# Optimization experiments

Measured on AMD Instinct MI355X. Metric: run time of the kernel, lower is better.

The kernel has to match this reference:

```python
"""Two layers of a conditioned hybrid decoder trunk (post-norm with DeepNorm residual scaling).

Inputs:  x (BATCH, SEQ, D_MODEL) residual stream, c (BATCH, D_MODEL) per-sequence
conditioning vector, plus per-layer parameters stacked on a leading DEPTH axis.
Output:  (BATCH, SEQ, D_MODEL).

Each layer = [hybrid token-mixing sub-layer] then [squared-ReLU MLP sub-layer], each as
  x <- LayerNorm(ALPHA * x + gate(c) * sublayer(x * (1 + scale(c)) + shift(c))).
The token-mixing sub-layer runs three causal mixers in parallel off ONE combined input
projection: RWKV-7 time mixing (8 heads x 64), a Conformer convolution module (512 ch,
width-31 causal depthwise conv) and a multi-scale causal pooling mixer (4 groups x 128,
windows 2/4/8/16). Each branch is projected to D_MODEL, the three are merged by
per-channel sigmoid gates computed from the same input, then one output projection.
"""
import jax
import jax.numpy as jnp
from jax import lax

D_MODEL = 1024
BATCH = 8
SEQ = 8192
DEPTH = 2

RW_HEADS = 8
RW_HEAD = 64
RW = RW_HEADS * RW_HEAD
RW_LORA_W = 64
RW_LORA_A = 64
RW_LORA_G = 128
RW_LORA_V = 32
RW_GN_EPS = 64e-5
CV = 512
CONV_WIDTH = 31
POOL_WINDOWS = (2, 4, 8, 16)
N_POOL = len(POOL_WINDOWS)
PW = 512
PG = PW // N_POOL
N_BRANCH = 3
D_FF = 4 * D_MODEL
N_ADA = 6
LN_EPS = 1e-5
ALPHA = (2 * DEPTH) ** 0.25
BETA = (8 * DEPTH) ** -0.25

RW_SHIFT = 3 * RW + RW_LORA_W + RW_LORA_A + RW_LORA_G
CV_OFF = RW_SHIFT
PL_OFF = CV_OFF + 2 * CV
GT_OFF = PL_OFF + PW
C_MAIN = GT_OFF + N_BRANCH * D_MODEL


def _layernorm(x, g, b, eps=LN_EPS):
    xf = x.astype(jnp.float32)
    mu = xf.mean(-1, keepdims=True)
    var = jnp.square(xf - mu).mean(-1, keepdims=True)
    y = (xf - mu) * lax.rsqrt(var + eps)
    return (y * g.astype(jnp.float32) + b.astype(jnp.float32)).astype(x.dtype)


def _token_shift(z, mu):
    """RWKV token shift on projected columns: z_t + mu * (z_{t-1} - z_t), z_{-1} = 0."""
    prev = jnp.pad(z[:, :-1], ((0, 0), (1, 0), (0, 0)))
    return z + (prev - z) * mu


def _rwkv7_recurrence(r, w, k, v, a, b):
    """All inputs (B,S,H,N) float32. State S (B,H,N_v,N_k):
    S_t = S_{t-1} diag(w_t) + (S_{t-1} a_t) b_t^T + v_t k_t^T ;  y_t = S_t r_t."""
    Bn, S, H, N = r.shape

    def step(state, inp):
        r_t, w_t, k_t, v_t, a_t, b_t = inp
        sa = jnp.einsum('bhvk,bhk->bhv', state, a_t)
        state = (state * w_t[:, :, None, :] + sa[..., None] * b_t[:, :, None, :]
                 + v_t[..., None] * k_t[:, :, None, :])
        y_t = jnp.einsum('bhvk,bhk->bhv', state, r_t)
        return state, y_t

    s0 = jnp.zeros((Bn, H, N, N), jnp.float32)
    xs = tuple(jnp.moveaxis(t, 1, 0) for t in (r, w, k, v, a, b))
    _, y = lax.scan(step, s0, xs)
    return jnp.moveaxis(y, 0, 1)


def _rwkv7_branch(z, lv, v_first, w0, w2, a0, a2, g2, v0, v2, k_k, k_a, r_k, gn_g, gn_b, w_o):
    """z: token-shifted RWKV columns (B,S,RW_SHIFT); lv: value-residual LoRA input or None."""
    Bn, S, _ = z.shape
    f32 = jnp.float32
    r, k, v, lw, la, lg = jnp.split(
        z, [RW, 2 * RW, 3 * RW, 3 * RW + RW_LORA_W, 3 * RW + RW_LORA_W + RW_LORA_A], axis=-1)
    w_log = -jax.nn.softplus(-(w0 + jnp.tanh(lw) @ w2).astype(f32)) - 0.5
    decay = jnp.exp(-jnp.exp(w_log))
    a = jax.nn.sigmoid(a0 + la @ a2)
    g = jax.nn.sigmoid(lg) @ g2
    if v_first is None:
        v_first = v
    else:
        v = v + (v_first - v) * jax.nn.sigmoid(v0 + lv @ v2)

    def heads(t):
        return t.astype(f32).reshape(Bn, S, RW_HEADS, RW_HEAD)

    kk = heads(k * k_k)
    kk = kk / jnp.maximum(jnp.sqrt(jnp.sum(kk * kk, -1, keepdims=True)), 1e-12)
    a_h = heads(a)
    k_h = heads(k * (1 + (a - 1) * k_a))
    r_h = heads(r)
    v_h = heads(v)
    y = _rwkv7_recurrence(r_h, decay.reshape(Bn, S, RW_HEADS, RW_HEAD), k_h, v_h, -kk, kk * a_h)
    mu = y.mean(-1, keepdims=True)
    var = jnp.square(y - mu).mean(-1, keepdims=True)
    y = (y - mu) * lax.rsqrt(var + RW_GN_EPS)
    y = y.reshape(Bn, S, RW) * gn_g.astype(f32) + gn_b.astype(f32)
    bonus = jnp.sum(r_h * k_h * r_k.astype(f32), -1, keepdims=True) * v_h
    y = (y + bonus.reshape(Bn, S, RW)).astype(z.dtype) * g
    return y @ w_o, v_first


def _conv_branch(u, conv_w, conv_b, ln_g, ln_b, w_o):
    """Conformer convolution module: GLU -> causal depthwise conv -> LN -> swish -> pointwise."""
    val, gate = jnp.split(u, 2, axis=-1)
    h = val * jax.nn.sigmoid(gate)
    h = lax.conv_general_dilated(
        h, conv_w[:, None, :], window_strides=(1,),
        padding=((CONV_WIDTH - 1, 0),),
        dimension_numbers=('NWC', 'WIO', 'NWC'),
        feature_group_count=CV) + conv_b
    h = jax.nn.silu(_layernorm(h, ln_g, ln_b))
    return h @ w_o


def _pool_branch(p, lin_w, scale, w_o):
    """Causal multi-scale pooling: per group, trailing-window mean minus token, group linear map."""
    Bn, S, _ = p.shape
    pf = p.astype(jnp.float32)
    cs = jnp.cumsum(pf, axis=1)
    t1 = jnp.arange(1, S + 1, dtype=jnp.float32)[None, :, None]
    outs = []
    for gi, win in enumerate(POOL_WINDOWS):
        sl = slice(gi * PG, (gi + 1) * PG)
        csg = cs[..., sl]
        lower = jnp.pad(csg[:, :S - win], ((0, 0), (win, 0), (0, 0)))
        mean = (csg - lower) / jnp.minimum(t1, float(win))
        outs.append(mean - pf[..., sl])
    pooled = jnp.stack(outs, axis=2).astype(p.dtype)
    mixed = jnp.einsum('bsgc,gcd->bsgd', pooled, lin_w).reshape(Bn, S, PW)
    return (mixed * scale) @ w_o


def setup_inputs(seed: int = 0) -> dict:
    key = jax.random.key(seed)
    ks = iter(jax.random.split(key, 40))
    f32 = jnp.float32

    def nrm(shape, s):
        return jax.random.normal(next(ks), shape, f32) * s

    def unif(shape, lo, hi):
        return jax.random.uniform(next(ks), shape, f32, lo, hi)

    L, D, Lv = DEPTH, D_MODEL, DEPTH - 1
    return {
        "x": nrm((BATCH, SEQ, D), 1.0),
        "c": nrm((BATCH, D), 1.0),
        "ada_w": nrm((L, D, N_ADA * D), 0.5 * D ** -0.5),
        "ada_b": nrm((L, N_ADA * D), 0.02),
        "w_in": nrm((L, D, C_MAIN), D ** -0.5),
        "w_in_vres": nrm((Lv, D, RW_LORA_V), D ** -0.5),
        "shift_mu": unif((L, RW_SHIFT), 0.0, 1.0),
        "shift_mu_vres": unif((Lv, RW_LORA_V), 0.0, 1.0),
        "rw_w0": unif((L, RW), -5.0, -1.0),
        "rw_w2": nrm((L, RW_LORA_W, RW), 0.5 * RW_LORA_W ** -0.5),
        "rw_a0": nrm((L, RW), 0.1),
        "rw_a2": nrm((L, RW_LORA_A, RW), 0.5 * RW_LORA_A ** -0.5),
        "rw_g2": nrm((L, RW_LORA_G, RW), RW_LORA_G ** -0.5),
        "rw_v0": 1.0 + nrm((Lv, RW), 0.1),
        "rw_v2": nrm((Lv, RW_LORA_V, RW), 0.5 * RW_LORA_V ** -0.5),
        "rw_kk": 0.85 + nrm((L, RW), 0.05),
        "rw_ka": 1.0 + nrm((L, RW), 0.05),
        "rw_rk": nrm((L, RW_HEADS, RW_HEAD), 0.1),
        "rw_gn_g": 1.0 + nrm((L, RW), 0.05),
        "rw_gn_b": nrm((L, RW), 0.02),
        "rw_wo": nrm((L, RW, D), BETA * RW ** -0.5),
        "cv_w": nrm((L, CONV_WIDTH, CV), CONV_WIDTH ** -0.5),
        "cv_b": nrm((L, CV), 0.02),
        "cv_ln_g": 1.0 + nrm((L, CV), 0.05),
        "cv_ln_b": nrm((L, CV), 0.02),
        "cv_wo": nrm((L, CV, D), BETA * CV ** -0.5),
        "pl_w": nrm((L, N_POOL, PG, PG), PG ** -0.5),
        "pl_scale": 1.0 + nrm((L, PW), 0.1),
        "pl_wo": nrm((L, PW, D), BETA * PW ** -0.5),
        "w_out": nrm((L, D, D), BETA * D ** -0.5),
        "ln_m_g": 1.0 + nrm((L, D), 0.05),
        "ln_m_b": nrm((L, D), 0.02),
        "mlp_w1": nrm((L, D, D_FF), BETA * D ** -0.5),
        "mlp_w2": nrm((L, D_FF, D), BETA * D_FF ** -0.5),
        "ln_f_g": 1.0 + nrm((L, D), 0.05),
        "ln_f_b": nrm((L, D), 0.02),
    }


def reference(x, c, ada_w, ada_b, w_in, w_in_vres, shift_mu, shift_mu_vres,
              rw_w0, rw_w2, rw_a0, rw_a2, rw_g2, rw_v0, rw_v2, rw_kk, rw_ka, rw_rk,
              rw_gn_g, rw_gn_b, rw_wo, cv_w, cv_b, cv_ln_g, cv_ln_b, cv_wo,
              pl_w, pl_scale, pl_wo, w_out, ln_m_g, ln_m_b, mlp_w1, mlp_w2,
              ln_f_g, ln_f_b):
    Bn, S, D = x.shape
    cond = jax.nn.silu(c)
    v_first = None
    for l in range(DEPTH):
        ada = (cond @ ada_w[l] + ada_b[l])[:, None, :]
        sh_m, sc_m, gt_m, sh_f, sc_f, gt_f = jnp.split(ada, N_ADA, axis=-1)

        h = x * (1 + sc_m) + sh_m
        if l == 0:
            proj = h @ w_in[l]
            lv = None
        else:
            proj = h @ jnp.concatenate([w_in[l], w_in_vres[l - 1]], axis=1)
            lv = _token_shift(proj[..., C_MAIN:], shift_mu_vres[l - 1])
        z = _token_shift(proj[..., :RW_SHIFT], shift_mu[l])
        u = proj[..., CV_OFF:PL_OFF]
        p = proj[..., PL_OFF:GT_OFF]
        gates = jax.nn.sigmoid(proj[..., GT_OFF:C_MAIN]).reshape(Bn, S, N_BRANCH, D)

        y_rw, v_first = _rwkv7_branch(
            z, lv, v_first, rw_w0[l], rw_w2[l], rw_a0[l], rw_a2[l], rw_g2[l],
            rw_v0[l - 1] if l > 0 else None, rw_v2[l - 1] if l > 0 else None,
            rw_kk[l], rw_ka[l], rw_rk[l], rw_gn_g[l], rw_gn_b[l], rw_wo[l])
        y_cv = _conv_branch(u, cv_w[l], cv_b[l], cv_ln_g[l], cv_ln_b[l], cv_wo[l])
        y_pl = _pool_branch(p, pl_w[l], pl_scale[l], pl_wo[l])
        merged = gates[:, :, 0] * y_rw + gates[:, :, 1] * y_cv + gates[:, :, 2] * y_pl
        x = _layernorm(ALPHA * x + gt_m * (merged @ w_out[l]), ln_m_g[l], ln_m_b[l])

        h = x * (1 + sc_f) + sh_f
        y_ff = jnp.square(jax.nn.relu(h @ mlp_w1[l])) @ mlp_w2[l]
        x = _layernorm(ALPHA * x + gt_f * y_ff, ln_f_g[l], ln_f_b[l])
    return x
```

## Files before the change

kernel.hip:

```cpp
#include <hip/hip_runtime.h>
#include <hip/hip_cooperative_groups.h>
#include <cstdio>
#include <cstdint>
namespace cg = cooperative_groups;
__device__ __forceinline__ int opq_tid() { int t = threadIdx.x; asm volatile("" : "+v"(t)); return t; }
__device__ __forceinline__ int opq_bid() { int t = blockIdx.x; asm volatile("" : "+s"(t)); return t; }
__device__ __forceinline__ int opq_gdim() { int t = gridDim.x; asm volatile("" : "+s"(t)); return t; }
#ifndef DUPM
#define DUPM 0
#endif
#ifndef PHM
#define PHM 0x7fff
#endif
namespace pg8 {
#define PG8_LAS __attribute__((address_space(3)))
typedef unsigned short bf16_t;
typedef short bf16x8 __attribute__((ext_vector_type(8)));
typedef float f32x4 __attribute__((ext_vector_type(4)));
typedef unsigned u32x4 __attribute__((ext_vector_type(4)));
constexpr int BM = 256, BK = 64, HALF = 128, HTB = HALF * BK * 2  , STAGE_BYTES = 8 * HTB, NXCD = 8, WGM = 8;

__host__ __device__ __forceinline__ int lds_byte(int r, int c) { const int st = (r >> 4) * 2 + (c >> 5), rr = r & 15, cc = c & 31, ob = rr * 64 + cc * 2; return st * 1024 + (ob ^ (((ob >> 9) & 1) << 5)); }
__host__ __device__ __forceinline__ void stage_rc(int b, int& R, int& C) { const int st = b / 1024, sb = b % 1024, swz = sb ^ (((sb >> 9) & 1) << 5); R = (st >> 1) * 16 + swz / 64; C = (st & 1) * 32 + (swz % 64) / 2; }
__host__ __device__ __forceinline__ int perm32(int rho) { const int n = rho >> 4, i = rho & 15; return 8 * (i >> 2) + 4 * n + (i & 3); }

struct Unit { int pm, pn; };
struct Gemm { const bf16_t* A; const bf16_t* A1; const bf16_t* A2; int segt; const bf16_t* Bt; int M, N, K;
    __device__ __forceinline__ const bf16_t* a_of(int pn) const { return segt == 0 ? A : (pn < segt ? A : (pn < 2 * segt ? A1 : A2)); } };

struct StaticOrder {
    int nM, nN, nwg, G, c;
    __host__ __device__ void init(int M, int N, int G_, int c_) { nM = M / BM; nN = N / BM; nwg = nM * nN; G = G_; c = c_; }
    __host__ __device__ bool next(int i, Unit& u) const {
        const long L = (long)i * G + c; if (L >= nwg) return false;
        int wgid = (int)L; { const int q = nwg / NXCD, r = nwg % NXCD, xcd = wgid % NXCD, off = wgid / NXCD; wgid = (xcd < r ? xcd * (q + 1) : r * (q + 1) + (xcd - r) * q) + off; }
        const int nig = WGM * nN, gid = wgid / nig, fm = gid * WGM, gsz = (nM - fm) < WGM ? (nM - fm) : WGM;
        u.pm = fm + ((wgid % nig) % gsz); u.pn = (wgid % nig) / gsz; return true;
    }
    __device__ __forceinline__ void a_ready(const Unit&) const {}
    __device__ __forceinline__ void done(const Unit&) const {}
};
__device__ __forceinline__ unsigned cvt_pk_bf16(float lo, float hi) { unsigned r; asm volatile("v_cvt_pk_bf16_f32 %0, %1, %2" : "=v"(r) : "v"(lo), "v"(hi)); return r; }
template <class Epi, class Sched, bool ALIGN_EPI = false, bool SP2 = false>
__device__ __forceinline__ void gemm_phase(PG8_LAS unsigned char* lds, const Gemm g, const Sched& S, const Epi& E) {
    const int tid = opq_tid(), wid = __builtin_amdgcn_readfirstlane(tid >> 6), lane = tid & 63, wr = wid >> 2, wc = wid & 3, fr = lane & 15, fq = lane >> 4;
    const int K = g.K, nt = K / BK;
    unsigned voffA[2], voffB[2];
#pragma unroll
    for (int i = 0; i < 2; ++i) { int R, C; stage_rc(tid * 16 + i * 8192, R, C); const int Rb = Epi::PERM ? ((R & ~31) + perm32(R & 31)) : R;
        voffA[i] = (unsigned)(R * K + C) * 2u; voffB[i] = (unsigned)(Rb * K + C) * 2u; }
    const size_t kstep = (size_t)(BK * 2);
    const size_t hstep = (size_t)HALF * K * 2;
    const size_t tstep = 2 * hstep;
    const unsigned ldsw = (unsigned)wid * 1024u;
    const int aoff = lds_byte(wr * 64 + fr, fq * 8), boff = lds_byte(wc * 32 + fr, fq * 8);
#define PG8_SA(b, h) (((b) * 2 + (h)) * HTB)
#define PG8_SB(b, h) ((4 + (b) * 2 + (h)) * HTB)
#define PG8_STAGE(bufoff, gbase, voff) do { _Pragma("unroll") for (int _i = 0; _i < 2; ++_i) \
        __builtin_amdgcn_global_load_lds((const unsigned*)((const char*)(gbase) + (voff)[_i]), (PG8_LAS unsigned*)(lds + (bufoff) + ldsw + _i * 8192), 16, 0, 0); } while (0)
#define PG8_LDA(dst, b, h) do { _Pragma("unroll") for (int m = 0; m < 4; ++m) _Pragma("unroll") for (int k = 0; k < 2; ++k) dst[m][k] = *(const PG8_LAS bf16x8*)(lds + PG8_SA(b, h) + aoff + m * 2048 + k * 1024); } while (0)
#define PG8_LDB(dst, b, h) do { _Pragma("unroll") for (int n = 0; n < 2; ++n) _Pragma("unroll") for (int k = 0; k < 2; ++k) dst[n][k] = *(const PG8_LAS bf16x8*)(lds + PG8_SB(b, h) + boff + n * 2048 + k * 1024); } while (0)
#define PG8_MMA(ai, bj, At, Bt) do { __builtin_amdgcn_s_setprio(1); _Pragma("unroll") for (int m = 0; m < 4; ++m) _Pragma("unroll") for (int n = 0; n < 2; ++n) _Pragma("unroll") for (int k = 0; k < 2; ++k) \
        acc[ai][bj][m][n] = __builtin_amdgcn_mfma_f32_16x16x32_bf16(Bt[n][k], At[m][k], acc[ai][bj][m][n], 0, 0, 0); __builtin_amdgcn_s_setprio(0); } while (0)
#define PG8_WAIT_V(n) asm volatile("s_waitcnt vmcnt(" #n ")" ::: "memory")
#define PG8_WAIT_L(n) asm volatile("s_waitcnt lgkmcnt(" #n ")" ::: "memory")
#define PG8_BAR __builtin_amdgcn_s_barrier()
#define PG8_SCHED __builtin_amdgcn_sched_barrier(0)
    Unit cur, nxt; int ui = 0;
    if (!S.next(0, cur)) return;
    f32x4 acc[2][2][4][2];
#pragma unroll
    for (int a = 0; a < 2; ++a)
#pragma unroll
        for (int b = 0; b < 2; ++b)
#pragma unroll
            for (int m = 0; m < 4; ++m)
#pragma unroll
                for (int n = 0; n < 2; ++n) acc[a][b][m][n] = (f32x4){0.f, 0.f, 0.f, 0.f};
    bf16x8 At[4][2], B0[2][2], B1[2][2];
    const char* cA = (const char*)g.a_of(cur.pn) + (size_t)cur.pm * tstep; const char* cB = (const char*)g.Bt + (size_t)cur.pn * tstep;
    S.a_ready(cur);
    if constexpr (SP2) {
        PG8_STAGE(PG8_SB(0, 0), cB, voffB); PG8_STAGE(PG8_SB(0, 1), cB + hstep, voffB); PG8_STAGE(PG8_SA(0, 0), cA, voffA); PG8_STAGE(PG8_SA(0, 1), cA + hstep, voffA);
        if (wr == 1) PG8_BAR;
        PG8_WAIT_V(2); PG8_BAR;
        PG8_STAGE(PG8_SB(1, 0), cB + kstep, voffB); PG8_STAGE(PG8_SA(1, 0), cA + kstep, voffA); PG8_STAGE(PG8_SB(1, 1), cB + hstep + kstep, voffB);
        PG8_WAIT_V(6); PG8_BAR;
    } else {
        PG8_STAGE(PG8_SB(0, 0), cB, voffB); PG8_STAGE(PG8_SA(0, 0), cA, voffA); PG8_STAGE(PG8_SB(0, 1), cB + hstep, voffB); PG8_STAGE(PG8_SA(0, 1), cA + hstep, voffA);
        if (wr == 1) PG8_BAR;
        PG8_WAIT_V(4); PG8_BAR;
        PG8_STAGE(PG8_SB(1, 0), cB + kstep, voffB); PG8_STAGE(PG8_SA(1, 0), cA + kstep, voffA); PG8_STAGE(PG8_SB(1, 1), cB + hstep + kstep, voffB);
        PG8_WAIT_V(6); PG8_BAR;
    }
    for (;;) {
        const bool has_next = S.next(ui + 1, nxt);
        const char* nA = has_next ? (const char*)g.a_of(nxt.pn) + (size_t)nxt.pm * tstep : cA; const char* nB = has_next ? (const char*)g.Bt + (size_t)nxt.pn * tstep : cB;
        for (int t = 0; t < nt; t += 2) {
            const bool last = (t == nt - 2);
            const char* a1 = cA + (size_t)(t + 1) * kstep;
            const char* a2 = last ? nA : cA + (size_t)(t + 2) * kstep; const char* b2 = last ? nB : cB + (size_t)(t + 2) * kstep;
            const char* a3 = a2 + kstep; const char* b3 = b2 + kstep;
            if (last && has_next) S.a_ready(nxt);
            if constexpr (SP2) {
            PG8_LDB(B0, 0, 0); PG8_LDB(B1, 0, 1); PG8_SCHED; PG8_LDA(At, 0, 0); PG8_STAGE(PG8_SA(1, 1), a1 + hstep, voffA);
            PG8_WAIT_V(8); PG8_WAIT_L(0); PG8_BAR; PG8_MMA(0, 0, At, B0); PG8_MMA(0, 1, At, B1); PG8_BAR; PG8_SCHED;
            PG8_LDA(At, 0, 1); PG8_STAGE(PG8_SB(0, 0), b2, voffB); PG8_STAGE(PG8_SB(0, 1), b2 + hstep, voffB); PG8_STAGE(PG8_SA(0, 0), a2, voffA);
            PG8_WAIT_V(8); PG8_WAIT_L(0); PG8_BAR; PG8_MMA(1, 0, At, B0); PG8_MMA(1, 1, At, B1); PG8_BAR; PG8_SCHED;
            PG8_LDB(B0, 1, 0); PG8_LDB(B1, 1, 1); PG8_SCHED; PG8_LDA(At, 1, 0); PG8_STAGE(PG8_SA(0, 1), a2 + hstep, voffA);
            PG8_WAIT_V(8); PG8_WAIT_L(0); PG8_BAR; PG8_MMA(0, 0, At, B0); PG8_MMA(0, 1, At, B1); PG8_BAR; PG8_SCHED;
            PG8_LDA(At, 1, 1); PG8_STAGE(PG8_SB(1, 0), b3, voffB); PG8_STAGE(PG8_SB(1, 1), b3 + hstep, voffB); PG8_STAGE(PG8_SA(1, 0), a3, voffA);
            PG8_WAIT_V(8); PG8_WAIT_L(0); PG8_BAR; PG8_MMA(1, 0, At, B0); PG8_MMA(1, 1, At, B1); PG8_BAR; PG8_SCHED;
            } else {
            PG8_LDB(B0, 0, 0); PG8_SCHED; PG8_LDA(At, 0, 0); PG8_STAGE(PG8_SA(1, 1), a1 + hstep, voffA);
            PG8_WAIT_L(8); PG8_BAR; PG8_WAIT_L(0); PG8_MMA(0, 0, At, B0); PG8_BAR; PG8_SCHED;
            PG8_LDB(B1, 0, 1); PG8_STAGE(PG8_SB(0, 0), b2, voffB);
            PG8_BAR; PG8_WAIT_L(0); PG8_MMA(0, 1, At, B1); PG8_BAR;
            PG8_LDA(At, 0, 1); PG8_STAGE(PG8_SA(0, 0), a2, voffA);
            PG8_BAR; PG8_WAIT_L(0); PG8_MMA(1, 0, At, B0); PG8_BAR; PG8_SCHED;
            PG8_STAGE(PG8_SB(0, 1), b2 + hstep, voffB);
            PG8_WAIT_V(6); PG8_BAR; PG8_MMA(1, 1, At, B1); PG8_BAR;
            PG8_LDB(B0, 1, 0); PG8_SCHED; PG8_LDA(At, 1, 0); PG8_STAGE(PG8_SA(0, 1), a2 + hstep, voffA);
            PG8_WAIT_L(8); PG8_BAR; PG8_WAIT_L(0); PG8_MMA(0, 0, At, B0); PG8_BAR; PG8_SCHED;
            PG8_LDB(B1, 1, 1); PG8_STAGE(PG8_SB(1, 0), b3, voffB);
            PG8_BAR; PG8_WAIT_L(0); PG8_MMA(0, 1, At, B1); PG8_BAR;
            PG8_LDA(At, 1, 1); PG8_STAGE(PG8_SA(1, 0), a3, voffA);
            PG8_BAR; PG8_WAIT_L(0); PG8_MMA(1, 0, At, B0); PG8_BAR; PG8_SCHED;
            PG8_STAGE(PG8_SB(1, 1), b3 + hstep, voffB);
            PG8_WAIT_V(6); PG8_BAR; PG8_MMA(1, 1, At, B1); PG8_BAR;
            }
        }
        if constexpr (ALIGN_EPI) { if (wr == 0) PG8_BAR; }
        if constexpr (!Epi::AFTER_DRAIN) { E(acc, cur, wr, wc, fr, fq); S.done(cur); }
        if (!has_next) break;
#pragma unroll
        for (int a = 0; a < 2; ++a)
#pragma unroll
            for (int b = 0; b < 2; ++b)
#pragma unroll
                for (int m = 0; m < 4; ++m)
#pragma unroll
                    for (int n = 0; n < 2; ++n) acc[a][b][m][n] = (f32x4){0.f, 0.f, 0.f, 0.f};
        cur = nxt; cA = nA; cB = nB; ++ui;
        if constexpr (ALIGN_EPI) { if (wr == 1) PG8_BAR; }
    }
    PG8_WAIT_V(0);
    if constexpr (!ALIGN_EPI) { if (wr == 0) PG8_BAR; }
    PG8_BAR;
    if constexpr (Epi::AFTER_DRAIN) { E.fused(acc, cur, wr, wc, fr, fq, lds, wid, lane); S.done(cur); }
#undef PG8_SA
#undef PG8_SB
#undef PG8_STAGE
#undef PG8_LDA
#undef PG8_LDB
#undef PG8_MMA
// ... 164 lines not shown
            else if (type == 3) { p0 = *(const f32x4*)(v0 + pc); p1 = *(const f32x4*)(v0 + pc + 4); }
#pragma unroll
            for (int ai = 0; ai < 2; ++ai)
#pragma unroll
                for (int m = 0; m < 4; ++m) { f32x4 v0_ = acc[ai][bj][m][0] + p0, v1_ = acc[ai][bj][m][1] + p1;
                    if (type != 2) {
                        const float sc = type == 0 ? 0.60653065971f : 1.f;
#pragma unroll
                        for (int i = 0; i < 4; ++i) { v0_[i] = sc * sigm(v0_[i]); v1_[i] = sc * sigm(v1_[i]); } }
                    store8(O + (size_t)(row0 + ai * 128 + m * 16) * ldc + cb, v0_, v1_); }
        }
    }
};
template <int MODE  > struct EpiBf {
    static constexpr bool PERM = true, AFTER_DRAIN = false;
    bf16* O; int ldc;
    __device__ __forceinline__ void operator()(const f32x4 (&acc)[2][2][4][2], const Unit& u, int wr, int wc, int fr, int fq) const {
        const int row0 = u.pm * 256 + wr * 64 + fr, col0 = u.pn * 256 + wc * 32 + 8 * fq;
#pragma unroll
        for (int ai = 0; ai < 2; ++ai)
#pragma unroll
            for (int m = 0; m < 4; ++m) { bf16* rp = O + (size_t)(row0 + ai * 128 + m * 16) * ldc + col0;
#pragma unroll
                for (int bj = 0; bj < 2; ++bj) { f32x4 v0 = acc[ai][bj][m][0], v1 = acc[ai][bj][m][1];
                    if (MODE == 1) {
#pragma unroll
                        for (int i = 0; i < 4; ++i) { const float a = fmaxf(v0[i], 0.f), b = fmaxf(v1[i], 0.f); v0[i] = a * a; v1[i] = b * b; } }
                    if (MODE == 2) { float p[8]; unpack8(*(const u32x4*)(rp + bj * 128), p);
#pragma unroll
                        for (int i = 0; i < 4; ++i) { v0[i] = sigm(v0[i]) * p[i]; v1[i] = sigm(v1[i]) * p[4 + i]; } }
                    store8(rp + bj * 128, v0, v1); } }
    }
};
struct EpiRes {
    static constexpr bool PERM = false, AFTER_DRAIN = false;
    const float* xin; float* out; const float* gt;
    __device__ __forceinline__ void operator()(const f32x4 (&acc)[2][2][4][2], const Unit& u, int wr, int wc, int fr, int fq) const {
        const float* gtb = gt + (size_t)(u.pm >> 5) * 6144; const int col0 = u.pn * 256 + wc * 32 + 4 * fq;
        f32x4 g4[2][2];
#pragma unroll
        for (int bj = 0; bj < 2; ++bj)
#pragma unroll
            for (int n = 0; n < 2; ++n) g4[bj][n] = *(const f32x4*)(gtb + col0 + bj * 128 + n * 16);
#pragma unroll
        for (int ai = 0; ai < 2; ++ai)
#pragma unroll
            for (int m = 0; m < 4; ++m) { const size_t off = (size_t)(u.pm * 256 + ai * 128 + wr * 64 + m * 16 + fr) * 1024 + col0;
#pragma unroll
                for (int bj = 0; bj < 2; ++bj)
#pragma unroll
                    for (int n = 0; n < 2; ++n) { const f32x4 x4 = *(const f32x4*)(xin + off + bj * 128 + n * 16);
                        *(f32x4*)(out + off + bj * 128 + n * 16) = x4 * ALPHA + g4[bj][n] * acc[ai][bj][m][n]; } }
    }
};

__device__ __forceinline__ void tr_item(const float* W, int N, int k0, int n0, bf16* dst, int K, LAS float* scr, int lane) {
#pragma unroll 8
    for (int i = 0; i < 32; ++i) { const int kk = 2 * i + (lane >> 5); scr[kk * 33 + (lane & 31)] = W[(size_t)(k0 + kk) * N + n0 + (lane & 31)]; }
    LDS_WAIT(); asm volatile("" ::: "memory");
    const int c = lane & 7;
#pragma unroll
    for (int j = 0; j < 4; ++j) { const int n = (lane >> 3) + 8 * j; const LAS float* s = scr + (8 * c) * 33 + n;
        u32x4 o; o.x = pk2(s[0 * 33], s[1 * 33]); o.y = pk2(s[2 * 33], s[3 * 33]); o.z = pk2(s[4 * 33], s[5 * 33]); o.w = pk2(s[6 * 33], s[7 * 33]);
        *(u32x4*)(dst + (size_t)n * K + 8 * c) = o; }
    LDS_WAIT(); asm volatile("" ::: "memory");
}
// ... 12 lines not shown
    LAS float* scr = (LAS float*)(lds + wave * 8448);
    for (int it = gw; it < 16656; it += NGW) {
        int r = it;
        if (r >= 16640) { const int kb = r - 16640; tr_item(a->in[5], 32, 64 * kb, 0, (bf16*)(ws + WS_WINA1) + (size_t)3328 * 1024 + 64 * kb, 1024, scr, lane); continue; }
        const int l = r >= 8320 ? 1 : 0; r -= l * 8320;
        if (r < 3200) { const int kb = r / 200, nb = r % 200; tr_item(a->in[4] + (size_t)l * 1024 * 6400, 6400, 64 * kb, 32 * nb, win_dst(ws, l, 32 * nb) + 64 * kb, 1024, scr, lane); continue; } r -= 3200;
        bf16* wbr = (bf16*)(ws + (l ? WS_WBR1 : WS_WBR0));
        if (r < 256) { const int kb = r >> 5, nb = r & 31; tr_item(a->in[20] + (size_t)l * 512 * 1024, 1024, 64 * kb, 32 * nb, wbr + (size_t)(32 * nb) * 512 + 64 * kb, 512, scr, lane); continue; } r -= 256;
        if (r < 256) { const int kb = r >> 5, nb = r & 31; tr_item(a->in[25] + (size_t)l * 512 * 1024, 1024, 64 * kb, 32 * nb, wbr + (size_t)(1024 + 32 * nb) * 512 + 64 * kb, 512, scr, lane); continue; } r -= 256;
        if (r < 512) { const int kb = r >> 5, nb = r & 31; tr_item(a->in[29] + (size_t)l * 1024 * 1024, 1024, 64 * kb, 32 * nb, (bf16*)(ws + (l ? WS_WOUT1 : WS_WOUT0)) + (size_t)(32 * nb) * 1024 + 64 * kb, 1024, scr, lane); continue; } r -= 512;
        if (r < 2048) { const int kb = r >> 7, nb = r & 127; tr_item(a->in[32] + (size_t)l * 1024 * 4096, 4096, 64 * kb, 32 * nb, (bf16*)(ws + (l ? WS_W1_1 : WS_W1_0)) + (size_t)(32 * nb) * 1024 + 64 * kb, 1024, scr, lane); continue; } r -= 2048;
        { const int kb = r >> 5, nb = r & 31; tr_item(a->in[33] + (size_t)l * 4096 * 1024, 1024, 64 * kb, 32 * nb, (bf16*)(ws + (l ? WS_W2_1 : WS_W2_0)) + (size_t)(32 * nb) * 4096 + 64 * kb, 4096, scr, lane); }
    }
    { u32x4* z = (u32x4*)((bf16*)(ws + WS_WINA1) + (size_t)3360 * 1024); for (int i = gt; i < 28672; i += NT) z[i] = (u32x4){0u, 0u, 0u, 0u}; }
    { bf16* w = (bf16*)(ws + WS_WLORA0);
      for (int i = gt; i < 1536 * 256; i += NT) { const int n = i >> 8, k = i & 255; float v = 0.f;
          if (n < 512) { if (k < 64) v = a->in[9][k * 512 + n]; }
          else if (n < 1024) { if (k >= 64 && k < 128) v = a->in[11][(k - 64) * 512 + n - 512]; }
          else { if (k >= 128) v = a->in[12][(k - 128) * 512 + n - 1024]; }
          w[i] = (bf16)f2bf(v); } }
    { bf16* w = (bf16*)(ws + WS_WLORA1);
      for (int i = gt; i < 2048 * 384; i += NT) { const int n = i / 384, k = i % 384; float v = 0.f;
          if (n < 512) { if (k < 64) v = a->in[9][64 * 512 + k * 512 + n]; }
          else if (n < 1024) { if (k >= 64 && k < 128) v = a->in[11][64 * 512 + (k - 64) * 512 + n - 512]; }
          else if (n < 1536) { if (k >= 128 && k < 256) v = a->in[12][128 * 512 + (k - 128) * 512 + n - 1024]; }
          else { if (k >= 256 && k < 288) v = a->in[14][(k - 256) * 512 + n - 1536]; }
          w[i] = (bf16)f2bf(v); } }
    for (int idx = gt; idx < 131072; idx += NT) {
        const int n = idx & 1023, cg8 = (idx >> 10) & 63, l = idx >> 16, g = cg8 >> 4, c0 = (cg8 & 15) * 8;
        const float* plw = a->in[26] + ((size_t)(l * 4 + g) * 128 + c0) * 128; const float* pls = a->in[27] + l * 512 + g * 128; const float* plo = a->in[28] + ((size_t)l * 512 + g * 128) * 1024 + n;
        float acc[8];
#pragma unroll
        for (int i = 0; i < 8; ++i) acc[i] = 0.f;
        for (int d = 0; d < 128; ++d) { const float bw = plo[(size_t)d * 1024] * pls[d];
#pragma unroll
            for (int i = 0; i < 8; ++i) acc[i] += plw[i * 128 + d] * bw; }
        bf16* wbr = (bf16*)(ws + (l ? WS_WBR1 : WS_WBR0));
        *(u32x4*)(wbr + (size_t)(2048 + n) * 512 + g * 128 + c0) = pack8(acc);
    }
    float* adap = (float*)(ws + WS_ADAP);
    for (int wt = gw; wt < 1536; wt += NGW) {
        const int l = wt / 768, r = wt % 768, cb = r >> 3, kc = r & 7, col = cb * 64 + lane;
#pragma unroll
        for (int i = 0; i < 16; ++i) { const int idx = lane + 64 * i, b = idx >> 7, kk = idx & 127; const float x = a->in[1][b * 1024 + kc * 128 + kk]; scr[idx] = x * sigm(x); }
        LDS_WAIT(); asm volatile("" ::: "memory");
        float acc[8];
#pragma unroll
        for (int b = 0; b < 8; ++b) acc[b] = 0.f;
        const float* wp = a->in[2] + ((size_t)l * 1024 + kc * 128) * 6144 + col;
#pragma unroll 4
        for (int kk = 0; kk < 128; ++kk) { const float w = wp[(size_t)kk * 6144];
#pragma unroll
            for (int b = 0; b < 8; ++b) acc[b] += scr[b * 128 + kk] * w; }
#pragma unroll
        for (int b = 0; b < 8; ++b) adap[((size_t)(l * 8 + kc) * 8 + b) * 6144 + col] = acc[b];
        LDS_WAIT(); asm volatile("" ::: "memory");
    }
}
__device__ __forceinline__ void p0b_phase(ArgsP a_) {
    const ArgsP a = launder(a_);
    const int tid = opq_tid(), lane = tid & 63, wave = tid >> 6, G = opq_gdim();
    const int gw = opq_bid() * 8 + wave, NGW = G * 8, gt = opq_bid() * 512 + tid, NT = G * 512;
    const float* adap = (const float*)(a->ws + WS_ADAP); float* ada = (float*)(a->ws + WS_ADA);
    for (int i = gt; i < 2 * 49152; i += NT) { const int l = i / 49152, r = i % 49152, col = r % 6144; float s = a->in[3][l * 6144 + col];
#pragma unroll
        for (int kc = 0; kc < 8; ++kc) s += adap[(size_t)(l * 8 + kc) * 49152 + r];
// ... 211 lines not shown
                sc_scan(s0, s1, 0, row, seg, lane, lds); __syncthreads();
                if (DUPM & 64) { f32x2 a0 = s0, a1 = s1; sc_scan(a0, a1, 1, row, seg, lane, lds); asm volatile("" :: "v"(a0), "v"(a1) : "memory"); }
                sc_scan(s0, s1, 1, row, seg, lane, lds); __syncthreads(); }
        } else {
            const int hl = tid - 256, cg = hl & 15, ch = h * 64 + 4 * cg, vc = h * 64 + 16 * rg + cg;
            const f32x4 mur = *(const f32x4*)(a->in[6] + l * 1792 + ch), muk = *(const f32x4*)(a->in[6] + l * 1792 + 512 + ch);
            const f32x4 kkc = *(const f32x4*)(a->in[15] + l * 512 + ch), kac = *(const f32x4*)(a->in[16] + l * 512 + ch);
            const float muv = a->in[6][l * 1792 + 1024 + vc];
            HSet SA, SB;
            sc_load(SA, 0, l, b, h, rg, hl, ZR, LO, ldlo, VF); sc_prep(SA, 0, 0, l, b, h, rg, hl, lds, VF, mur, muk, kkc, kac, muv);
            sc_load(SA, 1, l, b, h, rg, hl, ZR, LO, ldlo, VF); sc_load(SB, 2, l, b, h, rg, hl, ZR, LO, ldlo, VF);
            __syncthreads();
            for (int c = 0; c < 256; c += 2) {
                if (c > 0) sc_yred(c - 1, 1, b, h, rg, hl, lds, YRW);
                sc_prep(SA, c + 1, 1, l, b, h, rg, hl, lds, VF, mur, muk, kkc, kac, muv);
                if (DUPM & 32) { f32x4 m2 = mur; asm volatile("" : "+v"(m2) :: "memory"); sc_prep(SA, c + 1, 1, l, b, h, rg, hl, lds, VF, m2, muk, kkc, kac, muv); }
                sc_load(SA, c + 3, l, b, h, rg, hl, ZR, LO, ldlo, VF);
                __syncthreads();
                sc_yred(c, 0, b, h, rg, hl, lds, YRW);
                sc_prep(SB, c + 2, 0, l, b, h, rg, hl, lds, VF, mur, muk, kkc, kac, muv);
                if (DUPM & 32) { f32x4 m2 = mur; asm volatile("" : "+v"(m2) :: "memory"); sc_prep(SB, c + 2, 0, l, b, h, rg, hl, lds, VF, m2, muk, kkc, kac, muv); }
                sc_load(SB, c + 4, l, b, h, rg, hl, ZR, LO, ldlo, VF);
                __syncthreads();
            }
            sc_yred(255, 1, b, h, rg, hl, lds, YRW);
        }
        __syncthreads();
    }
}
__device__ __forceinline__ void post_phase(ArgsP a_, int l) {
    const ArgsP a = launder(a_);
    const int tid = opq_tid(), lane = tid & 63, wave = tid >> 6, gw = opq_bid() * 8 + wave, NGW = opq_gdim() * 8, c8 = 8 * lane;
    unsigned char* ar = a->ws + WS_AR;
    const bf16* ZR = (const bf16*)(ar + AR_ZR); const bf16* LO = (const bf16*)(ar + AR_LO); const int ldlo = l ? 2048 : 1536;
    const bf16* VF = (const bf16*)(a->ws + WS_VFIRST); bf16* YRW = (bf16*)(ar + AR_YRW);
    float mur[8], muk[8], muv[8], ka[8], rk[8], gng[8], gnb[8];
    load8f(a->in[6] + l * 1792 + c8, mur); load8f(a->in[6] + l * 1792 + 512 + c8, muk); load8f(a->in[6] + l * 1792 + 1024 + c8, muv);
    load8f(a->in[16] + l * 512 + c8, ka); load8f(a->in[17] + l * 512 + c8, rk); load8f(a->in[18] + l * 512 + c8, gng); load8f(a->in[19] + l * 512 + c8, gnb);
    for (int rb = gw; rb < 2048; rb += NGW)
        for (int rr = 0; rr < 32; ++rr) {
            const size_t m = (size_t)rb * 32 + rr; const int s = (int)(m & 8191);
            const bf16* zr = ZR + m * 1792 + c8; const bf16* lo = LO + m * ldlo + c8;
            float y[8], rt[8], kt[8], vt[8], rp[8], kp[8], vp[8], av[8], g[8];
            unpack8(*(const u32x4*)(YRW + m * 512 + c8), y);
            unpack8(*(const u32x4*)zr, rt); unpack8(*(const u32x4*)(zr + 512), kt); unpack8(*(const u32x4*)(zr + 1024), vt);
            if (s > 0) { unpack8(*(const u32x4*)(zr - 1792), rp); unpack8(*(const u32x4*)(zr - 1792 + 512), kp); unpack8(*(const u32x4*)(zr - 1792 + 1024), vp); }
            else {
#pragma unroll
                for (int i = 0; i < 8; ++i) { rp[i] = 0.f; kp[i] = 0.f; vp[i] = 0.f; } }
            unpack8(*(const u32x4*)(lo + 512), av); unpack8(*(const u32x4*)(lo + 1024), g);
            float bon = 0.f, sy = 0.f;
#pragma unroll
            for (int i = 0; i < 8; ++i) { const float r = rt[i] + (rp[i] - rt[i]) * mur[i], k = kt[i] + (kp[i] - kt[i]) * muk[i]; vt[i] = vt[i] + (vp[i] - vt[i]) * muv[i];
                bon += r * (k * (1.f + (av[i] - 1.f) * ka[i])) * rk[i]; sy += y[i]; }
            if (l) { float vm[8], vf[8]; unpack8(*(const u32x4*)(lo + 1536), vm); unpack8(*(const u32x4*)(VF + m * 512 + c8), vf);
#pragma unroll
                for (int i = 0; i < 8; ++i) vt[i] = vt[i] + (vf[i] - vt[i]) * vm[i]; }
            bon = red8(bon); const float mean = red8(sy) * (1.f / 64.f); float q = 0.f;
#pragma unroll
            for (int i = 0; i < 8; ++i) { y[i] -= mean; q += y[i] * y[i]; }
            const float rstd = 1.0f / sqrtf(red8(q) * (1.f / 64.f) + GN_EPS);
#pragma unroll
            for (int i = 0; i < 8; ++i) y[i] = (y[i] * rstd * gng[i] + gnb[i] + bon * vt[i]) * g[i];
            *(u32x4*)(YRW + m * 512 + c8) = pack8(y);
        }
}
__device__ __forceinline__ void combine_phase(ArgsP a_) {
    const ArgsP a = launder(a_);
    const int gt = opq_bid() * 512 + opq_tid(), NT = opq_gdim() * 512;
    const bf16* P = (const bf16*)(a->ws + WS_AR + AR_P); bf16* Hm = (bf16*)(a->ws + WS_H);
    for (int i = gt; i < M * 128; i += NT) { const size_t m = (size_t)(i >> 7); const int c8 = (i & 127) * 8; float p0[8], p1[8], p2[8];
        unpack8(*(const u32x4*)(P + m * 3072 + c8), p0); unpack8(*(const u32x4*)(P + m * 3072 + 1024 + c8), p1); unpack8(*(const u32x4*)(P + m * 3072 + 2048 + c8), p2);
#pragma unroll
        for (int q = 0; q < 8; ++q) p0[q] = (p0[q] + p1[q]) + p2[q];
        *(u32x4*)(Hm + m * 1024 + c8) = pack8(p0); }
}

// ... 13 lines not shown
    const ArgsP ak = (ArgsP)__builtin_amdgcn_kernarg_segment_ptr();

    if (PHM & 1) p0_phase(ak, lds); grid.sync();
    if (PHM & 2) p0b_phase(ak); GSYNC();
#pragma unroll 1
    for (int l = 0; l < 2; ++l) {
        if (PHM & 4) { const ArgsP a = launder(ak); const int G = opq_gdim(), bx = opq_bid(); unsigned char* ws = a->ws; unsigned char* ar = ws + WS_AR; bf16* H = (bf16*)(ws + WS_H); const float* adal = (const float*)(ws + WS_ADA) + l * 49152; (void)ar; (void)H; (void)adal;
          pg8::Gemm g{H, nullptr, nullptr, 0, (const bf16*)(ws + (l ? WS_WINA1 : WS_WINA0)), M, l ? 3584 : 3328, 1024};
          pg8::StaticOrder S; S.init(M, g.N, G, bx);
          EpiG1 E{(bf16*)(ar + AR_ZR), (bf16*)(ar + AR_CG), (bf16*)(ar + AR_PL), (bf16*)(ar + AR_LV)};
          pg8::gemm_phase<EpiG1, pg8::StaticOrder, true, true>(lds, g, S, E); }
        GSYNC();
        if (PHM & 8) prep_phase(ak, l, lds); GSYNC();
        if (DUPM & 1) { prep_phase(ak, l, lds); GSYNC(); }
        if (PHM & 16) { const ArgsP a = launder(ak); const int G = opq_gdim(), bx = opq_bid(); unsigned char* ws = a->ws; unsigned char* ar = ws + WS_AR; bf16* H = (bf16*)(ws + WS_H); const float* adal = (const float*)(ws + WS_ADA) + l * 49152; (void)ar; (void)H; (void)adal;
          pg8::Gemm g{(const bf16*)(ar + AR_LA), nullptr, nullptr, 0, (const bf16*)(ws + (l ? WS_WLORA1 : WS_WLORA0)), M, l ? 2048 : 1536, l ? 384 : 256};
          pg8::StaticOrder S; S.init(M, g.N, G, bx);
          EpiLora E{(bf16*)(ar + AR_LO), l ? 2048 : 1536, a->in[8] + l * 512, a->in[10] + l * 512, a->in[13]};
          pg8::gemm_phase<EpiLora, pg8::StaticOrder, true, true>(lds, g, S, E); }
        GSYNC();
        if (PHM & 32) scan_phase(ak, l, lds); GSYNC();
        if (DUPM & 16) { scan_phase(ak, l, lds); GSYNC(); }
        if (PHM & 64) post_phase(ak, l); GSYNC();
        if (DUPM & 2) { scan_phase(ak, l, lds); GSYNC(); post_phase(ak, l); GSYNC(); }
        if (DUPM & 4) { for (int q = 0; q < 16; ++q) GSYNC(); }
        if (PHM & 128) { const ArgsP a = launder(ak); const int G = opq_gdim(), bx = opq_bid(); unsigned char* ws = a->ws; unsigned char* ar = ws + WS_AR; bf16* H = (bf16*)(ws + WS_H); const float* adal = (const float*)(ws + WS_ADA) + l * 49152; (void)ar; (void)H; (void)adal;
          pg8::Gemm g{(const bf16*)(ar + AR_YRW), (const bf16*)(ar + AR_YCV), (const bf16*)(ar + AR_POOL), 4, (const bf16*)(ws + (l ? WS_WBR1 : WS_WBR0)), M, 3072, 512};
          pg8::StaticOrder S; S.init(M, g.N, G, bx);
          EpiBf<0> E{(bf16*)(ar + AR_P), 3072};
          pg8::gemm_phase<EpiBf<0>, pg8::StaticOrder, true, true>(lds, g, S, E); }
        GSYNC();
        if (PHM & 256) { const ArgsP a = launder(ak); const int G = opq_gdim(), bx = opq_bid(); unsigned char* ws = a->ws; unsigned char* ar = ws + WS_AR; bf16* H = (bf16*)(ws + WS_H); const float* adal = (const float*)(ws + WS_ADA) + l * 49152; (void)ar; (void)H; (void)adal;
          pg8::Gemm g{H, nullptr, nullptr, 0, (const bf16*)(ws + (l ? WS_WG1 : WS_WG0)), M, 3072, 1024};
          pg8::StaticOrder S; S.init(M, g.N, G, bx);
          EpiBf<2> E{(bf16*)(ar + AR_P), 3072};
          pg8::gemm_phase<EpiBf<2>, pg8::StaticOrder, true, true>(lds, g, S, E); }
        GSYNC();
        if (PHM & 512) combine_phase(ak); GSYNC();
        if (PHM & 1024) { const ArgsP a = launder(ak); const int G = opq_gdim(), bx = opq_bid(); unsigned char* ws = a->ws; unsigned char* ar = ws + WS_AR; bf16* H = (bf16*)(ws + WS_H); const float* adal = (const float*)(ws + WS_ADA) + l * 49152; (void)ar; (void)H; (void)adal;
          pg8::Gemm g{H, nullptr, nullptr, 0, (const bf16*)(ws + (l ? WS_WOUT1 : WS_WOUT0)), M, 1024, 1024};
          pg8::StaticOrder S; S.init(M, g.N, G, bx);
          EpiRes E{l ? (const float*)a->out : a->in[0], a->out, adal + 2 * 1024};
          pg8::gemm_phase<EpiRes, pg8::StaticOrder, true, true>(lds, g, S, E); }
        GSYNC();
        if (PHM & 2048) { const ArgsP a = launder(ak); const float* adal = (const float*)(a->ws + WS_ADA) + l * 49152;
          ln_phase(a->out, (bf16*)(a->ws + WS_H), a->in[30] + l * 1024, a->in[31] + l * 1024, adal + 3 * 1024, adal + 4 * 1024, true); }
        GSYNC();
        if (PHM & 4096) { const ArgsP a = launder(ak); const int G = opq_gdim(), bx = opq_bid(); unsigned char* ws = a->ws; unsigned char* ar = ws + WS_AR; bf16* H = (bf16*)(ws + WS_H); const float* adal = (const float*)(ws + WS_ADA) + l * 49152; (void)ar; (void)H; (void)adal;
          pg8::Gemm g{H, nullptr, nullptr, 0, (const bf16*)(ws + (l ? WS_W1_1 : WS_W1_0)), M, 4096, 1024};
          pg8::StaticOrder S; S.init(M, g.N, G, bx);
          EpiBf<1> E{(bf16*)(ar + AR_HID), 4096};
          pg8::gemm_phase<EpiBf<1>, pg8::StaticOrder, true, true>(lds, g, S, E); }
        GSYNC();
        if (PHM & 8192) { const ArgsP a = launder(ak); const int G = opq_gdim(), bx = opq_bid(); unsigned char* ws = a->ws; unsigned char* ar = ws + WS_AR; bf16* H = (bf16*)(ws + WS_H); const float* adal = (const float*)(ws + WS_ADA) + l * 49152; (void)ar; (void)H; (void)adal;
          pg8::Gemm g{(const bf16*)(ar + AR_HID), nullptr, nullptr, 0, (const bf16*)(ws + (l ? WS_W2_1 : WS_W2_0)), M, 1024, 4096};
          pg8::StaticOrder S; S.init(M, g.N, G, bx);
          EpiRes E{a->out, a->out, adal + 5 * 1024};
          pg8::gemm_phase<EpiRes, pg8::StaticOrder, true, true>(lds, g, S, E); }
        GSYNC();
        if (PHM & 16384) { const ArgsP a = launder(ak); const float* ada1 = (const float*)(a->ws + WS_ADA) + 49152;
          ln_phase(a->out, (bf16*)(a->ws + WS_H), a->in[34] + l * 1024, a->in[35] + l * 1024, ada1, ada1 + 1024, l == 0); }
        if (l == 0) GSYNC();
    }
}

extern "C" void kernel_launch(void* const* d_in, const int* in_sizes, int n_in, void* d_out, int out_size, void* d_ws, size_t ws_size, hipStream_t stream) {
    static int grid = 0;
    if (grid == 0) {
        if (n_in != 36 || out_size != M * D || ws_size < WS_END) { fprintf(stderr, "kernel_launch: unexpected shapes (n_in %d, out %d, ws %zu)\n", n_in, out_size, ws_size); grid = -1; return; }
        int dev = 0, cus = 0, per_cu = 0;
        hipGetDevice(&dev); hipDeviceGetAttribute(&cus, hipDeviceAttributeMultiprocessorCount, dev);
        hipFuncSetAttribute((const void*)fwd_kernel, hipFuncAttributeMaxDynamicSharedMemorySize, LDS_BYTES);
        hipOccupancyMaxActiveBlocksPerMultiprocessor(&per_cu, (const void*)fwd_kernel, 512, LDS_BYTES);
// ... 15 lines not shown
```

Measured before the change: 8.189 ms.

## Fuse sigmoid gate combine into gate GEMM epilogue and drop combine phase

The gate GEMM now walks its tiles in branch order, so the three branch tiles for a given output slot are processed in sequence by the same workgroup. Its epilogue applies the sigmoid, multiplies by the branch output and accumulates into the first slot of P. This removes the separate combine phase and one grid sync. The output projection then reads the merged activations directly from P using a new leading-dimension field. Smaller tweaks add unroll pragmas and __restrict__ qualifiers in the pool and RWKV post loops. The risk is that the in-place accumulation depends on the three branch tiles for a slot running in order, and the branch ordering may reduce L2 locality.

New measurement: 8.071 ms. About the same (-1.4%).

```diff
diff --git a/kernel.hip b/kernel.hip
--- a/kernel.hip
+++ b/kernel.hip
@@ -12,6 +12,12 @@
 #ifndef PHM
 #define PHM 0x7fff
 #endif
+#ifndef TPROBE
+#define TPROBE 0
+#endif
+#ifndef TMASK
+#define TMASK 0
+#endif
 namespace pg8 {
 #define PG8_LAS __attribute__((address_space(3)))
 typedef unsigned short bf16_t;
@@ -25,7 +31,7 @@
 __host__ __device__ __forceinline__ int perm32(int rho) { const int n = rho >> 4, i = rho & 15; return 8 * (i >> 2) + 4 * n + (i & 3); }
 
 struct Unit { int pm, pn; };
-struct Gemm { const bf16_t* A; const bf16_t* A1; const bf16_t* A2; int segt; const bf16_t* Bt; int M, N, K;
+struct Gemm { const bf16_t* A; const bf16_t* A1; const bf16_t* A2; int segt; const bf16_t* Bt; int M, N, K; int lda;
     __device__ __forceinline__ const bf16_t* a_of(int pn) const { return segt == 0 ? A : (pn < segt ? A : (pn < 2 * segt ? A1 : A2)); } };
 
 struct StaticOrder {
@@ -44,14 +50,15 @@
 template <class Epi, class Sched, bool ALIGN_EPI = false, bool SP2 = false>
 __device__ __forceinline__ void gemm_phase(PG8_LAS unsigned char* lds, const Gemm g, const Sched& S, const Epi& E) {
     const int tid = opq_tid(), wid = __builtin_amdgcn_readfirstlane(tid >> 6), lane = tid & 63, wr = wid >> 2, wc = wid & 3, fr = lane & 15, fq = lane >> 4;
-    const int K = g.K, nt = K / BK;
+    const int K = g.K, nt = K / BK, LDA = g.lda ? g.lda : g.K;
     unsigned voffA[2], voffB[2];
 #pragma unroll
     for (int i = 0; i < 2; ++i) { int R, C; stage_rc(tid * 16 + i * 8192, R, C); const int Rb = Epi::PERM ? ((R & ~31) + perm32(R & 31)) : R;
-        voffA[i] = (unsigned)(R * K + C) * 2u; voffB[i] = (unsigned)(Rb * K + C) * 2u; }
+        voffA[i] = (unsigned)(R * LDA + C) * 2u; voffB[i] = (unsigned)(Rb * K + C) * 2u; }
     const size_t kstep = (size_t)(BK * 2);
     const size_t hstep = (size_t)HALF * K * 2;
     const size_t tstep = 2 * hstep;
+    const size_t hstepA = (size_t)HALF * LDA * 2, tstepA = 2 * hstepA;
     const unsigned ldsw = (unsigned)wid * 1024u;
     const int aoff = lds_byte(wr * 64 + fr, fq * 8), boff = lds_byte(wc * 32 + fr, fq * 8);
 #define PG8_SA(b, h) (((b) * 2 + (h)) * HTB)
@@ -78,16 +85,16 @@
 #pragma unroll
                 for (int n = 0; n < 2; ++n) acc[a][b][m][n] = (f32x4){0.f, 0.f, 0.f, 0.f};
     bf16x8 At[4][2], B0[2][2], B1[2][2];
-    const char* cA = (const char*)g.a_of(cur.pn) + (size_t)cur.pm * tstep; const char* cB = (const char*)g.Bt + (size_t)cur.pn * tstep;
+    const char* cA = (const char*)g.a_of(cur.pn) + (size_t)cur.pm * tstepA; const char* cB = (const char*)g.Bt + (size_t)cur.pn * tstep;
     S.a_ready(cur);
     if constexpr (SP2) {
-        PG8_STAGE(PG8_SB(0, 0), cB, voffB); PG8_STAGE(PG8_SB(0, 1), cB + hstep, voffB); PG8_STAGE(PG8_SA(0, 0), cA, voffA); PG8_STAGE(PG8_SA(0, 1), cA + hstep, voffA);
+        PG8_STAGE(PG8_SB(0, 0), cB, voffB); PG8_STAGE(PG8_SB(0, 1), cB + hstep, voffB); PG8_STAGE(PG8_SA(0, 0), cA, voffA); PG8_STAGE(PG8_SA(0, 1), cA + hstepA, voffA);
         if (wr == 1) PG8_BAR;
         PG8_WAIT_V(2); PG8_BAR;
         PG8_STAGE(PG8_SB(1, 0), cB + kstep, voffB); PG8_STAGE(PG8_SA(1, 0), cA + kstep, voffA); PG8_STAGE(PG8_SB(1, 1), cB + hstep + kstep, voffB);
         PG8_WAIT_V(6); PG8_BAR;
     } else {
-        PG8_STAGE(PG8_SB(0, 0), cB, voffB); PG8_STAGE(PG8_SA(0, 0), cA, voffA); PG8_STAGE(PG8_SB(0, 1), cB + hstep, voffB); PG8_STAGE(PG8_SA(0, 1), cA + hstep, voffA);
+        PG8_STAGE(PG8_SB(0, 0), cB, voffB); PG8_STAGE(PG8_SA(0, 0), cA, voffA); PG8_STAGE(PG8_SB(0, 1), cB + hstep, voffB); PG8_STAGE(PG8_SA(0, 1), cA + hstepA, voffA);
         if (wr == 1) PG8_BAR;
         PG8_WAIT_V(4); PG8_BAR;
         PG8_STAGE(PG8_SB(1, 0), cB + kstep, voffB); PG8_STAGE(PG8_SA(1, 0), cA + kstep, voffA); PG8_STAGE(PG8_SB(1, 1), cB + hstep + kstep, voffB);
@@ -95,7 +102,7 @@
     }
     for (;;) {
         const bool has_next = S.next(ui + 1, nxt);
-        const char* nA = has_next ? (const char*)g.a_of(nxt.pn) + (size_t)nxt.pm * tstep : cA; const char* nB = has_next ? (const char*)g.Bt + (size_t)nxt.pn * tstep : cB;
+        const char* nA = has_next ? (const char*)g.a_of(nxt.pn) + (size_t)nxt.pm * tstepA : cA; const char* nB = has_next ? (const char*)g.Bt + (size_t)nxt.pn * tstep : cB;
         for (int t = 0; t < nt; t += 2) {
             const bool last = (t == nt - 2);
             const char* a1 = cA + (size_t)(t + 1) * kstep;
@@ -103,16 +110,16 @@
             const char* a3 = a2 + kstep; const char* b3 = b2 + kstep;
             if (last && has_next) S.a_ready(nxt);
             if constexpr (SP2) {
-            PG8_LDB(B0, 0, 0); PG8_LDB(B1, 0, 1); PG8_SCHED; PG8_LDA(At, 0, 0); PG8_STAGE(PG8_SA(1, 1), a1 + hstep, voffA);
+            PG8_LDB(B0, 0, 0); PG8_LDB(B1, 0, 1); PG8_SCHED; PG8_LDA(At, 0, 0); PG8_STAGE(PG8_SA(1, 1), a1 + hstepA, voffA);
             PG8_WAIT_V(8); PG8_WAIT_L(0); PG8_BAR; PG8_MMA(0, 0, At, B0); PG8_MMA(0, 1, At, B1); PG8_BAR; PG8_SCHED;
             PG8_LDA(At, 0, 1); PG8_STAGE(PG8_SB(0, 0), b2, voffB); PG8_STAGE(PG8_SB(0, 1), b2 + hstep, voffB); PG8_STAGE(PG8_SA(0, 0), a2, voffA);
             PG8_WAIT_V(8); PG8_WAIT_L(0); PG8_BAR; PG8_MMA(1, 0, At, B0); PG8_MMA(1, 1, At, B1); PG8_BAR; PG8_SCHED;
-            PG8_LDB(B0, 1, 0); PG8_LDB(B1, 1, 1); PG8_SCHED; PG8_LDA(At, 1, 0); PG8_STAGE(PG8_SA(0, 1), a2 + hstep, voffA);
+            PG8_LDB(B0, 1, 0); PG8_LDB(B1, 1, 1); PG8_SCHED; PG8_LDA(At, 1, 0); PG8_STAGE(PG8_SA(0, 1), a2 + hstepA, voffA);
             PG8_WAIT_V(8); PG8_WAIT_L(0); PG8_BAR; PG8_MMA(0, 0, At, B0); PG8_MMA(0, 1, At, B1); PG8_BAR; PG8_SCHED;
             PG8_LDA(At, 1, 1); PG8_STAGE(PG8_SB(1, 0), b3, voffB); PG8_STAGE(PG8_SB(1, 1), b3 + hstep, voffB); PG8_STAGE(PG8_SA(1, 0), a3, voffA);
             PG8_WAIT_V(8); PG8_WAIT_L(0); PG8_BAR; PG8_MMA(1, 0, At, B0); PG8_MMA(1, 1, At, B1); PG8_BAR; PG8_SCHED;
             } else {
-            PG8_LDB(B0, 0, 0); PG8_SCHED; PG8_LDA(At, 0, 0); PG8_STAGE(PG8_SA(1, 1), a1 + hstep, voffA);
+            PG8_LDB(B0, 0, 0); PG8_SCHED; PG8_LDA(At, 0, 0); PG8_STAGE(PG8_SA(1, 1), a1 + hstepA, voffA);
             PG8_WAIT_L(8); PG8_BAR; PG8_WAIT_L(0); PG8_MMA(0, 0, At, B0); PG8_BAR; PG8_SCHED;
             PG8_LDB(B1, 0, 1); PG8_STAGE(PG8_SB(0, 0), b2, voffB);
             PG8_BAR; PG8_WAIT_L(0); PG8_MMA(0, 1, At, B1); PG8_BAR;
@@ -120,7 +127,7 @@
             PG8_BAR; PG8_WAIT_L(0); PG8_MMA(1, 0, At, B0); PG8_BAR; PG8_SCHED;
             PG8_STAGE(PG8_SB(0, 1), b2 + hstep, voffB);
             PG8_WAIT_V(6); PG8_BAR; PG8_MMA(1, 1, At, B1); PG8_BAR;
-            PG8_LDB(B0, 1, 0); PG8_SCHED; PG8_LDA(At, 1, 0); PG8_STAGE(PG8_SA(0, 1), a2 + hstep, voffA);
+            PG8_LDB(B0, 1, 0); PG8_SCHED; PG8_LDA(At, 1, 0); PG8_STAGE(PG8_SA(0, 1), a2 + hstepA, voffA);
             PG8_WAIT_L(8); PG8_BAR; PG8_WAIT_L(0); PG8_MMA(0, 0, At, B0); PG8_BAR; PG8_SCHED;
             PG8_LDB(B1, 1, 1); PG8_STAGE(PG8_SB(1, 0), b3, voffB);
             PG8_BAR; PG8_WAIT_L(0); PG8_MMA(0, 1, At, B1); PG8_BAR;
@@ -351,6 +358,32 @@
                     store8(rp + bj * 128, v0, v1); } }
     }
 };
+struct BranchOrder {
+    pg8::StaticOrder S;
+    __device__ void init(int M_, int G_, int c_) { S.init(M_, 1024, G_, c_); }
+    __device__ bool next(int i, Unit& u) const { const int base = i / 3, br = i - 3 * base; Unit t; if (!S.next(base, t)) return false; u.pm = t.pm; u.pn = br * 4 + t.pn; return true; }
+    __device__ __forceinline__ void a_ready(const Unit&) const {}
+    __device__ __forceinline__ void done(const Unit&) const {}
+};
+struct EpiGate {
+    static constexpr bool PERM = true, AFTER_DRAIN = false;
+    bf16* P;
+    __device__ __forceinline__ void operator()(const f32x4 (&acc)[2][2][4][2], const Unit& u, int wr, int wc, int fr, int fq) const {
+        const int row0 = u.pm * 256 + wr * 64 + fr, br = u.pn >> 2, cown = u.pn * 256 + wc * 32 + 8 * fq, cslot = (u.pn & 3) * 256 + wc * 32 + 8 * fq;
+#pragma unroll
+        for (int ai = 0; ai < 2; ++ai)
+#pragma unroll
+            for (int m = 0; m < 4; ++m) { bf16* rp = P + (size_t)(row0 + ai * 128 + m * 16) * 3072;
+#pragma unroll
+                for (int bj = 0; bj < 2; ++bj) { f32x4 v0 = acc[ai][bj][m][0], v1 = acc[ai][bj][m][1]; float p[8]; unpack8(*(const u32x4*)(rp + cown + bj * 128), p);
+#pragma unroll
+                    for (int i = 0; i < 4; ++i) { v0[i] = sigm(v0[i]) * p[i]; v1[i] = sigm(v1[i]) * p[4 + i]; }
+                    if (br > 0) { float q[8]; unpack8(*(const u32x4*)(rp + cslot + bj * 128), q);
+#pragma unroll
+                        for (int i = 0; i < 4; ++i) { v0[i] += q[i]; v1[i] += q[4 + i]; } }
+                    store8(rp + cslot + bj * 128, v0, v1); } }
+    }
+};
 struct EpiRes {
     static constexpr bool PERM = false, AFTER_DRAIN = false;
     const float* xin; float* out; const float* gt;
@@ -429,6 +462,7 @@
         float acc[8];
 #pragma unroll
         for (int i = 0; i < 8; ++i) acc[i] = 0.f;
+#pragma unroll 8
         for (int d = 0; d < 128; ++d) { const float bw = plo[(size_t)d * 1024] * pls[d];
 #pragma unroll
             for (int i = 0; i < 8; ++i) acc[i] += plw[i * 128 + d] * bw; }
@@ -706,17 +740,18 @@
     const ArgsP a = launder(a_);
     const int tid = opq_tid(), lane = tid & 63, wave = tid >> 6, gw = opq_bid() * 8 + wave, NGW = opq_gdim() * 8, c8 = 8 * lane;
     unsigned char* ar = a->ws + WS_AR;
-    const bf16* ZR = (const bf16*)(ar + AR_ZR); const bf16* LO = (const bf16*)(ar + AR_LO); const int ldlo = l ? 2048 : 1536;
-    const bf16* VF = (const bf16*)(a->ws + WS_VFIRST); bf16* YRW = (bf16*)(ar + AR_YRW);
+    const bf16* __restrict__ ZR = (const bf16*)(ar + AR_ZR); const bf16* __restrict__ LO = (const bf16*)(ar + AR_LO); const int ldlo = l ? 2048 : 1536;
+    const bf16* __restrict__ VF = (const bf16*)(a->ws + WS_VFIRST); bf16* __restrict__ YRW = (bf16*)(ar + AR_YRW); const bf16* __restrict__ YRD = (const bf16*)(ar + AR_YRW);
     float mur[8], muk[8], muv[8], ka[8], rk[8], gng[8], gnb[8];
     load8f(a->in[6] + l * 1792 + c8, mur); load8f(a->in[6] + l * 1792 + 512 + c8, muk); load8f(a->in[6] + l * 1792 + 1024 + c8, muv);
     load8f(a->in[16] + l * 512 + c8, ka); load8f(a->in[17] + l * 512 + c8, rk); load8f(a->in[18] + l * 512 + c8, gng); load8f(a->in[19] + l * 512 + c8, gnb);
     for (int rb = gw; rb < 2048; rb += NGW)
+#pragma unroll 2
         for (int rr = 0; rr < 32; ++rr) {
             const size_t m = (size_t)rb * 32 + rr; const int s = (int)(m & 8191);
             const bf16* zr = ZR + m * 1792 + c8; const bf16* lo = LO + m * ldlo + c8;
             float y[8], rt[8], kt[8], vt[8], rp[8], kp[8], vp[8], av[8], g[8];
-            unpack8(*(const u32x4*)(YRW + m * 512 + c8), y);
+            unpack8(*(const u32x4*)(YRD + m * 512 + c8), y);
             unpack8(*(const u32x4*)zr, rt); unpack8(*(const u32x4*)(zr + 512), kt); unpack8(*(const u32x4*)(zr + 1024), vt);
             if (s > 0) { unpack8(*(const u32x4*)(zr - 1792), rp); unpack8(*(const u32x4*)(zr - 1792 + 512), kp); unpack8(*(const u32x4*)(zr - 1792 + 1024), vp); }
             else {
@@ -796,13 +831,12 @@
         GSYNC();
         if (PHM & 256) { const ArgsP a = launder(ak); const int G = opq_gdim(), bx = opq_bid(); unsigned char* ws = a->ws; unsigned char* ar = ws + WS_AR; bf16* H = (bf16*)(ws + WS_H); const float* adal = (const float*)(ws + WS_ADA) + l * 49152; (void)ar; (void)H; (void)adal;
           pg8::Gemm g{H, nullptr, nullptr, 0, (const bf16*)(ws + (l ? WS_WG1 : WS_WG0)), M, 3072, 1024};
-          pg8::StaticOrder S; S.init(M, g.N, G, bx);
-          EpiBf<2> E{(bf16*)(ar + AR_P), 3072};
-          pg8::gemm_phase<EpiBf<2>, pg8::StaticOrder, true, true>(lds, g, S, E); }
+          BranchOrder S; S.init(M, G, bx);
+          EpiGate E{(bf16*)(ar + AR_P)};
+          pg8::gemm_phase<EpiGate, BranchOrder, true, true>(lds, g, S, E); }
         GSYNC();
-        if (PHM & 512) combine_phase(ak); GSYNC();
         if (PHM & 1024) { const ArgsP a = launder(ak); const int G = opq_gdim(), bx = opq_bid(); unsigned char* ws = a->ws; unsigned char* ar = ws + WS_AR; bf16* H = (bf16*)(ws + WS_H); const float* adal = (const float*)(ws + WS_ADA) + l * 49152; (void)ar; (void)H; (void)adal;
-          pg8::Gemm g{H, nullptr, nullptr, 0, (const bf16*)(ws + (l ? WS_WOUT1 : WS_WOUT0)), M, 1024, 1024};
+          pg8::Gemm g{(const bf16*)(ar + AR_P), nullptr, nullptr, 0, (const bf16*)(ws + (l ? WS_WOUT1 : WS_WOUT0)), M, 1024, 1024, 3072};
           pg8::StaticOrder S; S.init(M, g.N, G, bx);
           EpiRes E{l ? (const float*)a->out : a->in[0], a->out, adal + 2 * 1024};
           pg8::gemm_phase<EpiRes, pg8::StaticOrder, true, true>(lds, g, S, E); }
```
